# Kernel optimization log

Hardware: AMD Instinct MI355X
Metric: run time of the kernel (lower is better)

The kernel has to match this reference:

```python
"""One inference step of a hybrid decoder trunk (DEPTH layers, parallel head groups, Hymba-style).

Each layer:
  h = RMSNorm(x); proj = h @ w_in, whose columns are split between two head groups:
    (A) multi-scale causal pooling mixer: 4 channel groups with trailing windows 2/4/8/16
        (cumulative-sum form, mean over available positions minus the token itself),
        then a per-group linear map and a learned per-channel scale;
    (B) RWKV-7 time mixer: 16 heads of 64, token shift, data-dependent decay,
        generalised delta-rule matrix state S <- S diag(w) + (S a) b^T + v k^T, y = S r,
        per-head GroupNorm, r*k bonus term, output gate.
  x = x + concat(A, B) @ w_out
  x = x + SwiGLU(RMSNorm(x))
Final RMSNorm.

Inputs:
  x_prompt    (BATCH, SEQ, D_MODEL)          new sequences at positions 0..SEQ-1
  x_sample    (DEC_BATCH, DEC_SEQ, D_MODEL)  new tokens at positions PAST_LEN..PAST_LEN+DEC_SEQ-1
  state_pool  (DEPTH, DEC_BATCH, POOL_HIST, POOL_WIDTH)             last 15 pooling-mixer input rows
  state_shift (DEPTH, DEC_BATCH, SHIFT_WIDTH)                       last projected RWKV row (token shift)
  state_wkv   (DEPTH, DEC_BATCH, N_HEADS, HEAD_DIM, HEAD_DIM)       RWKV-7 matrix state [value, key]
  followed by the layer weights.
Outputs (tuple):
  y_prompt          (BATCH, SEQ, D_MODEL)
  y_sample          (DEC_BATCH, DEC_SEQ, D_MODEL)
  new_pool_prompt   (DEPTH, BATCH, POOL_HIST, POOL_WIDTH)
  new_shift_prompt  (DEPTH, BATCH, SHIFT_WIDTH)
  new_wkv_prompt    (DEPTH, BATCH, N_HEADS, HEAD_DIM, HEAD_DIM)
  new_pool_sample   (DEPTH, DEC_BATCH, POOL_HIST, POOL_WIDTH)
  new_shift_sample  (DEPTH, DEC_BATCH, SHIFT_WIDTH)
  new_wkv_sample    (DEPTH, DEC_BATCH, N_HEADS, HEAD_DIM, HEAD_DIM)
"""
import jax
import jax.numpy as jnp
from jax import lax

D_MODEL = 2048
BATCH = 4
SEQ = 2048
DEPTH = 1
DEC_BATCH = 128
DEC_SEQ = 1
PAST_LEN = 16384

MIX_WIDTH = D_MODEL
POOL_WIDTH = MIX_WIDTH // 2
RWKV_WIDTH = MIX_WIDTH - POOL_WIDTH
POOL_WINDOWS = (2, 4, 8, 16)
N_POOL_GROUPS = len(POOL_WINDOWS)
POOL_GROUP = POOL_WIDTH // N_POOL_GROUPS
POOL_HIST = max(POOL_WINDOWS) - 1
HEAD_DIM = 64
N_HEADS = RWKV_WIDTH // HEAD_DIM
DECAY_RANK = 64
AAA_RANK = 64
GATE_RANK = 160
SHIFT_WIDTH = 3 * RWKV_WIDTH + DECAY_RANK + AAA_RANK + GATE_RANK
PROJ_WIDTH = POOL_WIDTH + SHIFT_WIDTH
D_FF = ((8 * D_MODEL + 3 * 256 - 1) // (3 * 256)) * 256
RMS_EPS = 1e-6
GN_EPS = 64e-5
NORM_EPS_SQ = 1e-24


def rmsnorm(x, g):
    x32 = x.astype(jnp.float32)
    y = x32 * lax.rsqrt(jnp.mean(x32 * x32, axis=-1, keepdims=True) + RMS_EPS)
    return (y * g.astype(jnp.float32)).astype(x.dtype)


def pool_mixer(u, prev, start, w_pool, pool_scale):
    B, T, _ = u.shape
    full = jnp.concatenate([prev.astype(u.dtype), u], axis=1)
    cs = jnp.pad(jnp.cumsum(full.astype(jnp.float32), axis=1), ((0, 0), (1, 0), (0, 0)))
    pos = (start + jnp.arange(T)).astype(jnp.float32)
    end = POOL_HIST + 1
    means = []
    for g, w in enumerate(POOL_WINDOWS):
        c = slice(g * POOL_GROUP, (g + 1) * POOL_GROUP)
        s = cs[:, end:end + T, c] - cs[:, end - w:end - w + T, c]
        cnt = jnp.minimum(pos + 1.0, float(w))
        means.append(s / cnt[None, :, None])
    pooled = jnp.concatenate(means, axis=-1) - u.astype(jnp.float32)
    pooled = pooled.reshape(B, T, N_POOL_GROUPS, POOL_GROUP)
    out = jnp.einsum('btgc,gcd->btgd', pooled, w_pool.astype(jnp.float32))
    out = out.reshape(B, T, POOL_WIDTH) * pool_scale.astype(jnp.float32)
    return out, full[:, -POOL_HIST:]


def wkv_scan(state0, r, decay, k, v, aa, bb):
    def step(S, inp):
        r_t, w_t, k_t, v_t, a_t, b_t = inp
        Sa = jnp.einsum('bhvk,bhk->bhv', S, a_t)
        S = S * w_t[:, :, None, :] + Sa[..., None] * b_t[:, :, None, :] + v_t[..., None] * k_t[:, :, None, :]
        y = jnp.einsum('bhvk,bhk->bhv', S, r_t)
        return S, y
    xs = (jnp.moveaxis(r, 1, 0), jnp.moveaxis(decay, 1, 0), jnp.moveaxis(k, 1, 0),
          jnp.moveaxis(v, 1, 0), jnp.moveaxis(aa, 1, 0), jnp.moveaxis(bb, 1, 0))
    S, ys = lax.scan(step, state0, xs)
    return jnp.moveaxis(ys, 0, 1), S


def rwkv7_mixer(p, shift_prev, wkv_prev, mu_shift, w0, w2, a0, a2, g2, k_k, k_a, r_k, gn_w, gn_b):
    B, T, _ = p.shape
    C = RWKV_WIDTH
    f32 = jnp.float32
    p32 = p.astype(f32)
    p_prev = jnp.concatenate([shift_prev.astype(f32)[:, None, :], p32[:, :-1]], axis=1)
    pm = p32 + (p_prev - p32) * mu_shift.astype(f32)
    r = pm[..., :C]
    k = pm[..., C:2 * C]
    v = pm[..., 2 * C:3 * C]
    o = 3 * C
    wd = pm[..., o:o + DECAY_RANK]
    o = o + DECAY_RANK
    ad = pm[..., o:o + AAA_RANK]
    o = o + AAA_RANK
    gd = pm[..., o:o + GATE_RANK]
    w = -jax.nn.softplus(-(w0.astype(f32) + jnp.tanh(wd) @ w2.astype(f32))) - 0.5
    decay = jnp.exp(-jnp.exp(w))
    a = jax.nn.sigmoid(a0.astype(f32) + ad @ a2.astype(f32))
    gate = jax.nn.sigmoid(gd) @ g2.astype(f32)
    kk = (k * k_k.astype(f32)).reshape(B, T, N_HEADS, HEAD_DIM)
    kk = kk * lax.rsqrt(jnp.maximum(jnp.sum(kk * kk, axis=-1, keepdims=True), NORM_EPS_SQ))
    k = k * (1.0 + (a - 1.0) * k_a.astype(f32))
    rh = r.reshape(B, T, N_HEADS, HEAD_DIM)
    kh = k.reshape(B, T, N_HEADS, HEAD_DIM)
    vh = v.reshape(B, T, N_HEADS, HEAD_DIM)
    ah = a.reshape(B, T, N_HEADS, HEAD_DIM)
    dh = decay.reshape(B, T, N_HEADS, HEAD_DIM)
    y, wkv_new = wkv_scan(wkv_prev.astype(f32), rh, dh, kh, vh, -kk, kk * ah)
    mu = jnp.mean(y, axis=-1, keepdims=True)
    var = jnp.mean(jnp.square(y - mu), axis=-1, keepdims=True)
    yn = ((y - mu) * lax.rsqrt(var + GN_EPS)).reshape(B, T, C) * gn_w.astype(f32) + gn_b.astype(f32)
    bonus = jnp.sum(rh * kh * r_k.astype(f32), axis=-1, keepdims=True) * vh
    out = (yn + bonus.reshape(B, T, C)) * gate
    return out, p[:, -1], wkv_new


def mixer_block(x, pool_prev, shift_prev, wkv_prev, start, norm_mix, w_in, w_pool, pool_scale,
                mu_shift, w0, w2, a0, a2, g2, k_k, k_a, r_k, gn_w, gn_b, w_out):
    h = rmsnorm(x, norm_mix)
    proj = jnp.einsum('btd,de->bte', h, w_in)
    pool_out, pool_new = pool_mixer(proj[..., :POOL_WIDTH], pool_prev, start, w_pool, pool_scale)
    rwkv_out, shift_new, wkv_new = rwkv7_mixer(proj[..., POOL_WIDTH:], shift_prev, wkv_prev, mu_shift,
                                               w0, w2, a0, a2, g2, k_k, k_a, r_k, gn_w, gn_b)
    mix = jnp.concatenate([pool_out, rwkv_out], axis=-1).astype(x.dtype)
    x = x + jnp.einsum('btc,cd->btd', mix, w_out)
    return x, pool_new, shift_new, wkv_new.astype(wkv_prev.dtype)


def swiglu_ffn(x, norm_ffn, w_gate, w_up, w_down):
    h = rmsnorm(x, norm_ffn)
    u = jax.nn.silu(h @ w_gate) * (h @ w_up)
    return x + u @ w_down


def setup_inputs(seed: int = 0) -> dict:
    key = jax.random.key(seed)
    ks = list(jax.random.split(key, 32))

    def nrm(i, shape, scale):
        return scale * jax.random.normal(ks[i], shape, jnp.float32)

    C = RWKV_WIDTH
    n = jnp.arange(C, dtype=jnp.float32) / (C - 1)
    w0_base = -6.0 + 5.0 * n ** 0.85 + 0.5
    return {
        "x_prompt": nrm(0, (BATCH, SEQ, D_MODEL), 1.0),
        "x_sample": nrm(1, (DEC_BATCH, DEC_SEQ, D_MODEL), 1.0),
        "state_pool": nrm(2, (DEPTH, DEC_BATCH, POOL_HIST, POOL_WIDTH), 1.0),
        "state_shift": nrm(3, (DEPTH, DEC_BATCH, SHIFT_WIDTH), 1.0),
        "state_wkv": nrm(4, (DEPTH, DEC_BATCH, N_HEADS, HEAD_DIM, HEAD_DIM), 0.5),
        "norm_mix": 1.0 + nrm(5, (DEPTH, D_MODEL), 0.02),
        "w_in": nrm(6, (DEPTH, D_MODEL, PROJ_WIDTH), D_MODEL ** -0.5),
        "w_pool": nrm(7, (DEPTH, N_POOL_GROUPS, POOL_GROUP, POOL_GROUP), POOL_GROUP ** -0.5),
        "pool_scale": 1.0 + nrm(8, (DEPTH, POOL_WIDTH), 0.1),
        "mu_shift": jax.random.uniform(ks[9], (DEPTH, SHIFT_WIDTH), jnp.float32),
        "w0": w0_base[None, :] + nrm(10, (DEPTH, C), 0.1),
        "w2": nrm(11, (DEPTH, DECAY_RANK, C), 0.5 * DECAY_RANK ** -0.5),
        "a0": nrm(12, (DEPTH, C), 0.1),
        "a2": nrm(13, (DEPTH, AAA_RANK, C), AAA_RANK ** -0.5),
        "g2": nrm(14, (DEPTH, GATE_RANK, C), GATE_RANK ** -0.5),
        "k_k": 0.85 + nrm(15, (DEPTH, C), 0.02),
        "k_a": 1.0 + nrm(16, (DEPTH, C), 0.02),
        "r_k": nrm(17, (DEPTH, N_HEADS, HEAD_DIM), 0.1),
        "gn_w": 1.0 + nrm(18, (DEPTH, C), 0.02),
        "gn_b": nrm(19, (DEPTH, C), 0.02),
        "w_out": nrm(20, (DEPTH, MIX_WIDTH, D_MODEL), MIX_WIDTH ** -0.5),
        "norm_ffn": 1.0 + nrm(21, (DEPTH, D_MODEL), 0.02),
        "w_gate": nrm(22, (DEPTH, D_MODEL, D_FF), D_MODEL ** -0.5),
        "w_up": nrm(23, (DEPTH, D_MODEL, D_FF), D_MODEL ** -0.5),
        "w_down": nrm(24, (DEPTH, D_FF, D_MODEL), D_FF ** -0.5),
        "norm_final": 1.0 + nrm(25, (D_MODEL,), 0.02),
    }


def reference(x_prompt, x_sample, state_pool, state_shift, state_wkv, norm_mix, w_in, w_pool,
              pool_scale, mu_shift, w0, w2, a0, a2, g2, k_k, k_a, r_k, gn_w, gn_b, w_out,
              norm_ffn, w_gate, w_up, w_down, norm_final):
    def run_group(x, pool_st, shift_st, wkv_st, start):
        pools, shifts, wkvs = [], [], []
        for l in range(DEPTH):
            x, p_new, s_new, w_new = mixer_block(
                x, pool_st[l], shift_st[l], wkv_st[l], start, norm_mix[l], w_in[l], w_pool[l],
                pool_scale[l], mu_shift[l], w0[l], w2[l], a0[l], a2[l], g2[l], k_k[l], k_a[l],
                r_k[l], gn_w[l], gn_b[l], w_out[l])
            x = swiglu_ffn(x, norm_ffn[l], w_gate[l], w_up[l], w_down[l])
            pools.append(p_new)
            shifts.append(s_new)
            wkvs.append(w_new)
        return rmsnorm(x, norm_final), jnp.stack(pools), jnp.stack(shifts), jnp.stack(wkvs)

    B = x_prompt.shape[0]
    pool0 = jnp.zeros((DEPTH, B, POOL_HIST, POOL_WIDTH), x_prompt.dtype)
    shift0 = jnp.zeros((DEPTH, B, SHIFT_WIDTH), x_prompt.dtype)
    wkv0 = jnp.zeros((DEPTH, B, N_HEADS, HEAD_DIM, HEAD_DIM), state_wkv.dtype)
    y_prompt, new_pool_prompt, new_shift_prompt, new_wkv_prompt = run_group(x_prompt, pool0, shift0, wkv0, 0)
    y_sample, new_pool_sample, new_shift_sample, new_wkv_sample = run_group(
        x_sample, state_pool, state_shift, state_wkv, PAST_LEN)
    return (y_prompt, y_sample, new_pool_prompt, new_shift_prompt, new_wkv_prompt,
            new_pool_sample, new_shift_sample, new_wkv_sample)
```

## Files before the change

### kernel.hip

```cpp
#include <hip/hip_runtime.h>
#include <hip/hip_cooperative_groups.h>
#include <cstdio>
namespace cg = cooperative_groups;

#define LAS __attribute__((address_space(3)))
typedef unsigned short bf16_t;
typedef short bf16x8 __attribute__((ext_vector_type(8)));
typedef float f32x4 __attribute__((ext_vector_type(4)));
typedef float f32x2 __attribute__((ext_vector_type(2)));
typedef unsigned u32x4 __attribute__((ext_vector_type(4)));
typedef unsigned u32x2 __attribute__((ext_vector_type(2)));

constexpr int D = 2048, TT = 2048, MPR = 8192, MSA = 128, MV = 8320, MPAD = 8448;
constexpr int PW = 1024, SW = 3360, PJ = 4384, PJP = 4608, DFF = 5632, CW = 1024, NH = 16;
constexpr int NTHR = 512, LDS_BYTES = 131072 + 16, LDS_ST_OFF = 131072;
constexpr float RMS_EPS = 1e-6f, GN_EPS = 64e-5f;

constexpr size_t WS_WIN = 0;
constexpr size_t WS_WOUT = WS_WIN + (size_t)PJP * D * 2;
constexpr size_t WS_WGU = WS_WOUT + (size_t)D * D * 2;
constexpr size_t WS_WDN = WS_WGU + (size_t)2 * DFF * D * 2;
constexpr size_t WS_WPOOL = WS_WDN + (size_t)D * DFF * 2;
constexpr size_t WS_WLORA = WS_WPOOL + (size_t)4 * 256 * 256 * 2;
constexpr size_t WS_R1 = WS_WLORA + (size_t)3 * 1024 * 256 * 2;
constexpr size_t WS_PROJ = WS_R1 + (size_t)MPAD * D * 2;
constexpr size_t WS_A = WS_PROJ + (size_t)MPAD * PJP * 2;
constexpr size_t WS_GATE = WS_A + (size_t)MPAD * CW * 2;
constexpr size_t WS_MIX = WS_GATE + (size_t)MPAD * CW * 2;
constexpr size_t WS_ROWSQ = WS_MIX + (size_t)MPAD * D * 2;
constexpr size_t WS_BONUS = WS_ROWSQ + (size_t)2 * MPAD * 4;
constexpr size_t WS_BAR = WS_BONUS + (size_t)MV * NH * 4;
constexpr size_t WS_END = WS_BAR + 16384;
static_assert((size_t)MPAD * DFF * 2 <= (WS_MIX - WS_PROJ), "U must fit in proj+a+gate");
constexpr size_t R1_POOLED = 0, R1_L = (size_t)MPAD * PW * 2;
constexpr int KS6 = 8, KS8 = 11;
static_assert((size_t)KS6 * MSA * D * 4 <= (size_t)MPAD * CW * 2 && (size_t)KS8 * MSA * D * 4 <= (size_t)MPAD * D * 2, "partial buffers alias WS_A / WS_R1");

constexpr size_t OUT_Y = 0;
constexpr size_t OUT_POOLP = (size_t)MV * D;
constexpr size_t OUT_SHIFTP = OUT_POOLP + (size_t)4 * 15 * PW;
constexpr size_t OUT_WKVP = OUT_SHIFTP + (size_t)4 * SW;
constexpr size_t OUT_POOLS = OUT_WKVP + (size_t)4 * NH * 64 * 64;
constexpr size_t OUT_SHIFTS = OUT_POOLS + (size_t)MSA * 15 * PW;
constexpr size_t OUT_WKVS = OUT_SHIFTS + (size_t)MSA * SW;
constexpr size_t SCR_Y = 0;
constexpr size_t SCR_DEC = (size_t)MPR * CW;
static_assert(SCR_DEC + (size_t)MV * CW <= OUT_POOLP, "scratch must fit in the y region");

struct Params { const float* in[26]; float* out; unsigned char* ws; int multi; int phase; };

__device__ __forceinline__ float bf2f(unsigned b) { return __uint_as_float(b << 16); }
__device__ __forceinline__ unsigned f2bf(float f) { unsigned u = __float_as_uint(f); u += 0x7FFFu + ((u >> 16) & 1u); return u >> 16; }
__device__ __forceinline__ unsigned pk_bf16(float lo, float hi) { unsigned r; asm volatile("v_cvt_pk_bf16_f32 %0, %1, %2" : "=v"(r) : "v"(lo), "v"(hi)); return r; }
template <int CTRL> __device__ __forceinline__ float dpp(float x) { return __int_as_float(__builtin_amdgcn_update_dpp(0, __float_as_int(x), CTRL, 0xF, 0xF, true)); }
__device__ __forceinline__ float red16(float x) {
    x += dpp<0x128>(x); x += dpp<0x124>(x); x += dpp<0x4E>(x); x += dpp<0xB1>(x); return x;
}
__device__ __forceinline__ float wsum(float x) { x = red16(x); x += __shfl_xor(x, 16); x += __shfl_xor(x, 32); return x; }
__device__ __forceinline__ float fma_(float a, float b, float c) { float d; asm("v_fma_f32 %0, %1, %2, %3" : "=v"(d) : "v"(a), "v"(b), "v"(c)); return d; }
__device__ __forceinline__ f32x2 pkmul_(f32x2 a, f32x2 b) { f32x2 d; asm("v_pk_mul_f32 %0, %1, %2" : "=v"(d) : "v"(a), "v"(b)); return d; }
__device__ __forceinline__ f32x2 pkfma_(f32x2 a, f32x2 b, f32x2 c) { f32x2 d; asm("v_pk_fma_f32 %0, %1, %2, %3" : "=v"(d) : "v"(a), "v"(b), "v"(c)); return d; }
__device__ __forceinline__ f32x2 pkfma_b(f32x2 a, f32x2 s, f32x2 c) { f32x2 d; asm("v_pk_fma_f32 %0, %1, %2, %3 op_sel_hi:[1,0,1]" : "=v"(d) : "v"(a), "v"(s), "v"(c)); return d; }
__device__ __forceinline__ f32x2 lo2(f32x4 v) { return __builtin_shufflevector(v, v, 0, 1); }
__device__ __forceinline__ f32x2 hi2(f32x4 v) { return __builtin_shufflevector(v, v, 2, 3); }
__device__ __forceinline__ float mul_(float a, float b) { float d; asm("v_mul_f32 %0, %1, %2" : "=v"(d) : "v"(a), "v"(b)); return d; }
__device__ __forceinline__ float sigmoidf_(float x) { return 1.0f / (1.0f + __expf(-x)); }

#define WG_BAR() do { asm volatile("s_waitcnt lgkmcnt(0)" ::: "memory"); __builtin_amdgcn_s_barrier(); asm volatile("" ::: "memory"); } while (0)

#define XB_TMO      128
#define XB_XCNT(j)  (256  + 64 * (j))
#define XB_XSUB(j)  (1280 + 64 * (j))
#define XB_XGEN(j)  (2304 + 64 * (j))
// ... 68 lines not shown
        __builtin_amdgcn_fence(__ATOMIC_RELEASE, "agent");
        asm volatile("s_waitcnt vmcnt(0)" ::: "memory");
        __hip_atomic_fetch_add(ctr, 1u, __ATOMIC_RELAXED, __HIP_MEMORY_SCOPE_AGENT);
        while (__hip_atomic_load(ctr, __ATOMIC_RELAXED, __HIP_MEMORY_SCOPE_AGENT) < target) __builtin_amdgcn_s_sleep(4);
        __builtin_amdgcn_fence(__ATOMIC_ACQUIRE, "agent");
        asm volatile("s_waitcnt vmcnt(0)" ::: "memory");
    }
    __syncthreads();
}

namespace pg8 {
constexpr int BM = 256, BK = 64, HALF = 128, HTB = HALF * BK * 2, NXCD = 8, WGM = 8;
__device__ __forceinline__ int lds_byte(int r, int c) { const int st = (r >> 4) * 2 + (c >> 5), rr = r & 15, cc = c & 31, ob = rr * 64 + cc * 2; return st * 1024 + (ob ^ (((ob >> 9) & 1) << 5)); }
__device__ __forceinline__ void stage_rc(int b, int& R, int& C) { const int st = b / 1024, sb = b % 1024, swz = sb ^ (((sb >> 9) & 1) << 5); R = (st >> 1) * 16 + swz / 64; C = (st & 1) * 32 + (swz % 64) / 2; }
__device__ __forceinline__ int perm32(int rho) { const int n = rho >> 4, i = rho & 15; return 8 * (i >> 2) + 4 * n + (i & 3); }
struct Unit { int pm, pn, ks, koff; };
struct Gemm { const bf16_t* A; const bf16_t* Bt; int lda, ldb, K; };
struct StaticOrder {
    int nM, nN, nwg, G, c;
    __device__ void init(int M, int N, int G_, int c_) { nM = M / BM; nN = N / BM; nwg = nM * nN; G = G_; c = c_; }
    __device__ bool next(int i, Unit& u) const {
        const long L = (long)i * G + c; if (L >= nwg) return false;
        int wgid = (int)L; { const int q = nwg / NXCD, r = nwg % NXCD, xcd = wgid % NXCD, off = wgid / NXCD; wgid = (xcd < r ? xcd * (q + 1) : r * (q + 1) + (xcd - r) * q) + off; }
        const int nig = WGM * nN, gid = wgid / nig, fm = gid * WGM, gsz = (nM - fm) < WGM ? (nM - fm) : WGM;
        u.pm = fm + ((wgid % nig) % gsz); u.pn = (wgid % nig) / gsz; u.ks = 0; u.koff = 0; return true;
    }
};
struct SplitKOrder {
    int nN, nks, pm, kchunk, G, c;
    __device__ bool next(int i, Unit& u) const { const long L = (long)i * G + c; if (L >= (long)nN * nks) return false;
        u.pm = pm; u.pn = (int)(L % nN); u.ks = (int)(L / nN); u.koff = u.ks * kchunk; return true; }
};

template <class Epi, class Sched>
__device__ __forceinline__ void gemm_phase(LAS unsigned char* lds, const Gemm g, const Sched& S, const Epi& E) {
    const int tid = threadIdx.x, wid = __builtin_amdgcn_readfirstlane(tid >> 6), lane = tid & 63, wr = wid >> 2, wc = wid & 3, fr = lane & 15, fq = lane >> 4;
    const int K = g.K, nt = K / BK;
    unsigned voffA[2], voffB[2];
#pragma unroll
    for (int i = 0; i < 2; ++i) { int R, C; stage_rc(tid * 16 + i * 8192, R, C); const int Rb = Epi::PERM ? ((R & ~31) + perm32(R & 31)) : R;
        voffA[i] = (unsigned)(R * g.lda + C) * 2u; voffB[i] = (unsigned)(Rb * g.ldb + C) * 2u; }
    const size_t kstep = (size_t)(BK * 2);
    const size_t hstepA = (size_t)HALF * g.lda * 2, hstepB = (size_t)HALF * g.ldb * 2;
    const size_t tstepA = 2 * hstepA, tstepB = 2 * hstepB;
    const unsigned ldsw = (unsigned)wid * 1024u;
    const int aoff = lds_byte(wr * 64 + fr, fq * 8), boff = lds_byte(wc * 32 + fr, fq * 8);
#define PG8_SA(b, h) (((b) * 2 + (h)) * HTB)
#define PG8_SB(b, h) ((4 + (b) * 2 + (h)) * HTB)
// ... 7 lines not shown
#define PG8_WAIT_L(n) asm volatile("s_waitcnt lgkmcnt(" #n ")" ::: "memory")
#define PG8_BAR __builtin_amdgcn_s_barrier()
#define PG8_SCHED __builtin_amdgcn_sched_barrier(0)
    Unit cur, nxt; int ui = 0;
    if (!S.next(0, cur)) return;
    f32x4 acc[2][2][4][2];
#pragma unroll
    for (int a = 0; a < 2; ++a)
#pragma unroll
        for (int b = 0; b < 2; ++b)
#pragma unroll
            for (int m = 0; m < 4; ++m)
#pragma unroll
                for (int n = 0; n < 2; ++n) acc[a][b][m][n] = (f32x4){0.f, 0.f, 0.f, 0.f};
    bf16x8 At[4][2], B0[2][2], B1[2][2];
    const char* cA = (const char*)g.A + (size_t)cur.pm * tstepA + (size_t)cur.koff * 2; const char* cB = (const char*)g.Bt + (size_t)cur.pn * tstepB + (size_t)cur.koff * 2;
    PG8_STAGE(PG8_SB(0, 0), cB, voffB); PG8_STAGE(PG8_SA(0, 0), cA, voffA); PG8_STAGE(PG8_SB(0, 1), cB + hstepB, voffB); PG8_STAGE(PG8_SA(0, 1), cA + hstepA, voffA);
    if (wr == 1) PG8_BAR;
    PG8_WAIT_V(4); PG8_BAR;
    PG8_STAGE(PG8_SB(1, 0), cB + kstep, voffB); PG8_STAGE(PG8_SA(1, 0), cA + kstep, voffA); PG8_STAGE(PG8_SB(1, 1), cB + hstepB + kstep, voffB);
    PG8_WAIT_V(6); PG8_BAR;
    for (;;) {
        const bool has_next = S.next(ui + 1, nxt);
        const char* nA = has_next ? (const char*)g.A + (size_t)nxt.pm * tstepA + (size_t)nxt.koff * 2 : cA; const char* nB = has_next ? (const char*)g.Bt + (size_t)nxt.pn * tstepB + (size_t)nxt.koff * 2 : cB;
#pragma clang loop unroll(disable)
        for (int t = 0; t < nt; t += 2) {
            const bool last = (t == nt - 2);
            const char* a1 = cA + (size_t)(t + 1) * kstep;
            const char* a2 = last ? nA : cA + (size_t)(t + 2) * kstep; const char* b2 = last ? nB : cB + (size_t)(t + 2) * kstep;
            const char* a3 = a2 + kstep; const char* b3 = b2 + kstep;
            PG8_LDB(B0, 0, 0); PG8_SCHED; PG8_LDA(At, 0, 0); PG8_STAGE(PG8_SA(1, 1), a1 + hstepA, voffA);
            PG8_WAIT_L(8); PG8_BAR; PG8_WAIT_L(0); PG8_MMA(0, 0, At, B0); PG8_BAR; PG8_SCHED;
            PG8_LDB(B1, 0, 1); PG8_STAGE(PG8_SB(0, 0), b2, voffB);
            PG8_BAR; PG8_WAIT_L(0); PG8_MMA(0, 1, At, B1); PG8_BAR;
            PG8_LDA(At, 0, 1); PG8_STAGE(PG8_SA(0, 0), a2, voffA);
            PG8_BAR; PG8_WAIT_L(0); PG8_MMA(1, 0, At, B0); PG8_BAR; PG8_SCHED;
            PG8_STAGE(PG8_SB(0, 1), b2 + hstepB, voffB);
            PG8_WAIT_V(6); PG8_BAR; PG8_MMA(1, 1, At, B1); PG8_BAR;
            PG8_LDB(B0, 1, 0); PG8_SCHED; PG8_LDA(At, 1, 0); PG8_STAGE(PG8_SA(0, 1), a2 + hstepA, voffA);
// ... 50 lines not shown
#pragma unroll
                for (int m = 0; m < 4; ++m) {
                    f32x4 v0 = acc[ai][bj][m][0], v1 = acc[ai][bj][m][1];
                    if (MODE == 0) { v0 = v0 * s0; v1 = v1 * s1; }
                    else {
#pragma unroll
                        for (int j = 0; j < 4; ++j) { v0[j] = sigmoidf_(v0[j] + s0[j]); v1[j] = sigmoidf_(v1[j] + s1[j]); } }
                    u32x4 w; w.x = pk_bf16(v0[0], v0[1]); w.y = pk_bf16(v0[2], v0[3]); w.z = pk_bf16(v1[0], v1[1]); w.w = pk_bf16(v1[2], v1[3]);
                    *(u32x4*)(O + (size_t)(row0 + ai * 128 + m * 16) * ldc + c) = w;
                }
        }
    }
};
struct EpiP3 {
    static constexpr bool PERM = true;
    int mode; bf16_t* Ob; float* Of; int ldc, coff; const float* vec;
    __device__ __forceinline__ void operator()(const f32x4 (&acc)[2][2][4][2], const Unit& u, int wr, int wc, int fr, int fq) const {
        const int row0 = u.pm * 256 + wr * 64 + fr, col0 = coff + u.pn * 256 + wc * 32 + 8 * fq;
#pragma unroll
        for (int bj = 0; bj < 2; ++bj) {
            const int c = col0 + bj * 128;
            const f32x4 one = (f32x4){1.f, 1.f, 1.f, 1.f};
            const f32x4 s0 = vec ? *(const f32x4*)(vec + c) : one, s1 = vec ? *(const f32x4*)(vec + c + 4) : one;
#pragma unroll
            for (int ai = 0; ai < 2; ++ai)
#pragma unroll
                for (int m = 0; m < 4; ++m) {
                    const int row = row0 + ai * 128 + m * 16;
                    f32x4 v0 = acc[ai][bj][m][0], v1 = acc[ai][bj][m][1];
                    if (mode == 0) { v0 = v0 * s0; v1 = v1 * s1; }
                    else if (mode == 1) {
#pragma unroll
                        for (int j = 0; j < 4; ++j) { v0[j] = sigmoidf_(v0[j] + s0[j]); v1[j] = sigmoidf_(v1[j] + s1[j]); } }
// ... 153 lines not shown
        const int t = t0 - (W - 1) + j;
        raw[j] = *(const unsigned*)(proj + (size_t)(b * TT + (t < 0 ? 0 : t)) * PJP + c);
    }
#pragma unroll
    for (int j = 0; j < 15 + W; ++j) {
        const int t = t0 - (W - 1) + j; const float zm = t < 0 ? 0.f : 1.f;
        ux[j] = bf2f(raw[j] & 0xffffu) * zm; uy[j] = bf2f(raw[j] >> 16) * zm;
    }
#pragma unroll
    for (int i = 0; i < 16; ++i) {
        const int t = t0 + i; float sx = 0.f, sy = 0.f;
#pragma unroll
        for (int j = 0; j < W; ++j) { sx += ux[i + j]; sy += uy[i + j]; }
        const float inv = 1.0f / (float)(t + 1 < W ? t + 1 : W);
        const float px = sx * inv - ux[i + W - 1], py = sy * inv - uy[i + W - 1];
        *(unsigned*)(pooled + (size_t)(b * TT + t) * PW + c) = pk_bf16(px, py);
    }
}

__global__ void __launch_bounds__(NTHR) hymba_fwd(Params P) {
    extern __shared__ __attribute__((aligned(16))) unsigned char lds_raw[];
    LAS unsigned char* lds = (LAS unsigned char*)lds_raw;
    const int G = gridDim.x, bid = blockIdx.x, gthreads = G * NTHR, gwaves = G * 8;
#define PHASE_IDS int tid = threadIdx.x; asm volatile("" : "+v"(tid)); const int lane = tid & 63, wave = tid >> 6, gtid = bid * NTHR + tid, gwave = bid * 8 + wave; (void)lane; (void)wave; (void)gtid; (void)gwave;
    unsigned char* ws = P.ws; float* out = P.out;
    const float* x_prompt = P.in[0]; const float* x_sample = P.in[1]; const float* state_pool = P.in[2]; const float* state_shift = P.in[3]; const float* state_wkv = P.in[4];
    const float* norm_mix = P.in[5]; const float* w_in = P.in[6]; const float* w_pool = P.in[7]; const float* pool_scale = P.in[8]; const float* mu_shift = P.in[9];
    const float* w0 = P.in[10]; const float* w2 = P.in[11]; const float* a0 = P.in[12]; const float* a2 = P.in[13]; const float* g2 = P.in[14];
    const float* k_k = P.in[15]; const float* k_a = P.in[16]; const float* r_k = P.in[17]; const float* gn_w = P.in[18]; const float* gn_b = P.in[19];
    const float* w_out = P.in[20]; const float* norm_ffn = P.in[21]; const float* w_gate = P.in[22]; const float* w_up = P.in[23]; const float* w_down = P.in[24]; const float* norm_final = P.in[25];
    bf16_t* WinT = (bf16_t*)(ws + WS_WIN); bf16_t* WoutT = (bf16_t*)(ws + WS_WOUT); bf16_t* WguT = (bf16_t*)(ws + WS_WGU); bf16_t* WdnT = (bf16_t*)(ws + WS_WDN);
    bf16_t* WpoolT = (bf16_t*)(ws + WS_WPOOL); bf16_t* WloraT = (bf16_t*)(ws + WS_WLORA);
    bf16_t* Hb = (bf16_t*)(ws + WS_R1); bf16_t* Pooled = (bf16_t*)(ws + WS_R1 + R1_POOLED); bf16_t* Lb = (bf16_t*)(ws + WS_R1 + R1_L); bf16_t* H2 = (bf16_t*)(ws + WS_R1);
    bf16_t* Proj = (bf16_t*)(ws + WS_PROJ); bf16_t* Ub = (bf16_t*)(ws + WS_PROJ); bf16_t* Ab = (bf16_t*)(ws + WS_A); bf16_t* Gb = (bf16_t*)(ws + WS_GATE);
    bf16_t* Mix = (bf16_t*)(ws + WS_MIX); float* rowsq1 = (float*)(ws + WS_ROWSQ); float* Bonus = (float*)(ws + WS_BONUS);
    unsigned* barctr = (unsigned*)(ws + WS_BAR);
    float* Yb = out + SCR_Y; float* Dec = out + SCR_DEC;
    float* Part6 = (float*)(ws + WS_A);
    float* Part8 = (float*)(ws + WS_R1);
    { LAS unsigned* st0 = (LAS unsigned*)(lds + LDS_ST_OFF); if (threadIdx.x < 2) st0[threadIdx.x] = 0u; }
    __syncthreads();
    const XcdBarrier xbar = xcd_barrier_post(barctr, (volatile LAS unsigned*)(lds + LDS_ST_OFF));
#ifndef P3SEL
#define P3SEL 15
#endif
#ifndef PHASE_MASK
#define PHASE_MASK 0x3ff
#endif
// ... 31 lines not shown
    if (P.multi == 2) cg::this_grid().sync();
    SEAM();

    if (IN(1)) {
        PHASE_IDS
        pg8::Gemm g{Hb, WinT, D, D, D}; pg8::StaticOrder S; S.init(MPAD, PJP, G, bid);
        EpiBf16<0> E{Proj, PJP, 0, nullptr};
        pg8::gemm_phase(lds, g, S, E);
    }
    SEAM();

    if (IN(2)) {
        PHASE_IDS
        for (int rb = bid; rb < MPR / 16; rb += G) {
            const int b = rb >> 7, t0 = (rb & 127) * 16, c = tid * 2, gq = tid >> 7;
            if (gq == 0) pool_block_prompt<2>(Proj, Pooled, b, t0, c);
            else if (gq == 1) pool_block_prompt<4>(Proj, Pooled, b, t0, c);
            else if (gq == 2) pool_block_prompt<8>(Proj, Pooled, b, t0, c);
            else pool_block_prompt<16>(Proj, Pooled, b, t0, c);
        }
        for (int b = bid; b < MSA; b += G) {
            const int c = tid * 2, W = 2 << (tid >> 7);
            const unsigned v = *(const unsigned*)(Proj + (size_t)(MPR + b) * PJP + c); const float ux = bf2f(v & 0xffffu), uy = bf2f(v >> 16);
            f32x2 pr[15];
#pragma unroll
            for (int j = 0; j < 15; ++j) pr[j] = *(const f32x2*)(state_pool + ((size_t)b * 15 + j) * PW + c);
            float sx = ux, sy = uy;
#pragma unroll
            for (int j = 1; j < 16; ++j) { const float mk = j < W ? 1.f : 0.f; sx += pr[15 - j][0] * mk; sy += pr[15 - j][1] * mk; }
            const float inv = 1.0f / (float)W;
            *(unsigned*)(Pooled + (size_t)(MPR + b) * PW + c) = pk_bf16(sx * inv - ux, sy * inv - uy);
            float* np = out + OUT_POOLS + (size_t)b * 15 * PW;
#pragma unroll
            for (int j = 0; j < 14; ++j) *(f32x2*)(np + (size_t)j * PW + c) = pr[j + 1];
            *(f32x2*)(np + (size_t)14 * PW + c) = (f32x2){ux, uy};
        }
        {
            constexpr int NIT = MV * 144;
            for (int base = gtid; base < NIT; base += 5 * gthreads) {
                unsigned cv[5], pv[5]; f32x2 mu[5]; int mm[5], cpo[5], sg[5], pcs[5]; bool val[5];
#pragma unroll
                for (int u = 0; u < 5; ++u) {
                    const int idx = base + u * gthreads; val[u] = idx < NIT; const int id2 = val[u] ? idx : 0;
                    const int m = id2 / 144, jp = id2 - m * 144, seg = jp < 32 ? 0 : (jp < 64 ? 1 : 2);
                    const int j = (jp - (seg == 0 ? 0 : (seg == 1 ? 32 : 64))) * 2, pc = (seg == 0 ? 3072 : (seg == 1 ? 3136 : 3200)) + j;
                    mm[u] = m; sg[u] = seg; cpo[u] = seg * 256 + j; pcs[u] = pc;
                    const int mprev = (m >= MPR || (m & (TT - 1)) == 0) ? m : m - 1;
                    cv[u] = *(const unsigned*)(Proj + (size_t)m * PJP + PW + pc);
                    pv[u] = *(const unsigned*)(Proj + (size_t)mprev * PJP + PW + pc);
                    mu[u] = *(const f32x2*)(mu_shift + pc);
                }
#pragma unroll
                for (int u = 0; u < 5; ++u) {
                    const int m = mm[u]; const float cx = bf2f(cv[u] & 0xffffu), cy = bf2f(cv[u] >> 16);
                    const float fm = (m & (TT - 1)) == 0 ? 0.f : 1.f;
                    float px = bf2f(pv[u] & 0xffffu) * fm, py = bf2f(pv[u] >> 16) * fm;
                    if (m >= MPR) { const f32x2 p = *(const f32x2*)(state_shift + (size_t)(m - MPR) * SW + pcs[u]); px = p[0]; py = p[1]; }
                    float vx = cx + (px - cx) * mu[u][0], vy = cy + (py - cy) * mu[u][1];
                    if (sg[u] == 0) { vx = tanhf(vx); vy = tanhf(vy); } else if (sg[u] == 2) { vx = sigmoidf_(vx); vy = sigmoidf_(vy); }
                    if (val[u]) *(unsigned*)(Lb + (size_t)m * 768 + cpo[u]) = pk_bf16(vx, vy);
                }
            }
        }
        for (int i = gtid; i < 4 * SW; i += gthreads) { const int b = i / SW, j = i - b * SW; out[OUT_SHIFTP + i] = bf2f(Proj[(size_t)(b * TT + TT - 1) * PJP + PW + j]); }
        for (int i = gtid; i < MSA * SW / 2; i += gthreads) { const int b = i / (SW / 2), j = (i - b * (SW / 2)) * 2; const unsigned v = *(const unsigned*)(Proj + (size_t)(MPR + b) * PJP + PW + j);
            *(f32x2*)(out + OUT_SHIFTS + (size_t)b * SW + j) = (f32x2){bf2f(v & 0xffffu), bf2f(v >> 16)}; }
        for (int i = gtid; i < 4 * 15 * PW; i += gthreads) { const int b = i / (15 * PW), r = i - b * 15 * PW, j = r / PW, c = r - j * PW; out[OUT_POOLP + i] = bf2f(Proj[(size_t)(b * TT + TT - 15 + j) * PJP + c]); }
    }
    SEAM();

    if (IN(3)) {
        PHASE_IDS
#pragma clang loop unroll(disable)
        for (int job = 0; job < 7; ++job) {
            const bool pool = job < 4; const int sgm = job - 4;
            pg8::Gemm g{pool ? Pooled + job * 256 : Lb + sgm * 256, pool ? WpoolT + (size_t)job * 65536 : WloraT + (size_t)sgm * CW * 256, pool ? PW : 768, 256, 256};
            const int rot = pool ? job * 33 : (sgm == 0 ? 132 : (sgm == 1 ? 8 : 140));
            pg8::StaticOrder S; S.init(MPAD, pool ? 256 : CW, G, (bid + G - rot % G) % G);
            EpiP3 E{pool ? 0 : (sgm == 0 ? 2 : (sgm == 1 ? 1 : 0)), pool ? Mix : (sgm == 1 ? Ab : Gb), Dec, pool ? D : CW, pool ? job * 256 : 0,
                    pool ? pool_scale : (sgm == 0 ? w0 : (sgm == 1 ? a0 : (const float*)nullptr))};
            pg8::gemm_phase(lds, g, S, E);
        }
    }
    SEAM();

    if (IN(4)) {
        PHASE_IDS
        LAS float* ldf = (LAS float*)lds;
        constexpr int REC = 392, TB = 16, NPS = TB / 4;
        for (int unit = bid; unit < 256; unit += G) {
            const int s = unit >> 2, b = s >> 4, h = s & 15, q = unit & 3;
            const int wv = __builtin_amdgcn_readfirstlane(tid >> 6);
            if (wv < 2) {
              const int crow = wv * 8 + (lane >> 3), kq = lane & 7; const bool first8 = kq == 0;
              f32x2 S2[4];
#pragma unroll
              for (int e = 0; e < 4; ++e) S2[e] = (f32x2){0.f, 0.f};
              const LAS float* recq0 = ldf + kq * 8; const LAS float* recv0 = ldf + 320 + q * 16 + crow;
              float* yp = Yb + (size_t)(b * TT + 7 - kq) * CW + h * 64 + q * 16 + crow;
              WG_BAR();
              for (int blk = 0; blk < TT / TB; ++blk) {
                    const int bo = (blk & 1) * (TB * REC);
                    const LAS float* recq = recq0 + bo; const LAS float* recv = recv0 + bo; const LAS float* recs = ldf + bo + 384;
                    f32x4 av0 = *(const LAS f32x4*)(recq), av1 = *(const LAS f32x4*)(recq + 4), bv0 = *(const LAS f32x4*)(recq + 64), bv1 = *(const LAS f32x4*)(recq + 68);
                    f32x4 dw0 = *(const LAS f32x4*)(recq + 128), dw1 = *(const LAS f32x4*)(recq + 132), kt0 = *(const LAS f32x4*)(recq + 192), kt1 = *(const LAS f32x4*)(recq + 196);
                    f32x4 wr0 = *(const LAS f32x4*)(recq + 256), wr1 = *(const LAS f32x4*)(recq + 260);
                    float vv = recv[0]; f32x2 sc = *(const LAS f32x2*)(recs);
                    float yacc = 0.f;
#pragma unroll
                    for (int st = 0; st < TB; ++st) {
                        const f32x4 a0 = av0, a1 = av1, b0 = bv0, b1 = bv1, d0 = dw0, d1 = dw1, k0 = kt0, k1 = kt1, w0_ = wr0, w1_ = wr1; const float vv_ = vv; const f32x2 sc_ = sc;
                        if (st + 1 < TB) {
                            const int o = (st + 1) * REC;
                            av0 = *(const LAS f32x4*)(recq + o); av1 = *(const LAS f32x4*)(recq + o + 4); bv0 = *(const LAS f32x4*)(recq + o + 64); bv1 = *(const LAS f32x4*)(recq + o + 68);
                            dw0 = *(const LAS f32x4*)(recq + o + 128); dw1 = *(const LAS f32x4*)(recq + o + 132); kt0 = *(const LAS f32x4*)(recq + o + 192); kt1 = *(const LAS f32x4*)(recq + o + 196);
                            wr0 = *(const LAS f32x4*)(recq + o + 256); wr1 = *(const LAS f32x4*)(recq + o + 260);
                            vv = recv[o]; sc = *(const LAS f32x2*)(recs + o);
                        }
                        const f32x2 pa = pkfma_(S2[3], hi2(a1), pkfma_(S2[2], lo2(a1), pkfma_(S2[1], hi2(a0), pkmul_(S2[0], lo2(a0)))));
                        const f32x2 py = pkfma_(S2[3], hi2(w1_), pkfma_(S2[2], lo2(w1_), pkfma_(S2[1], hi2(w0_), pkmul_(S2[0], lo2(w0_)))));
                        float da = pa[0] + pa[1], dy = py[0] + py[1];
                        da = red8(da); dy = red8(dy);
                        const float y = dy + da * sc_[0] + vv_ * sc_[1];
                        { f32x2 dab, vvb; dab[0] = da; dab[1] = da; vvb[0] = vv_; vvb[1] = vv_;
                          S2[0] = pkfma_b(lo2(k0), vvb, pkfma_b(lo2(b0), dab, pkmul_(S2[0], lo2(d0)))); S2[1] = pkfma_b(hi2(k0), vvb, pkfma_b(hi2(b0), dab, pkmul_(S2[1], hi2(d0))));
                          S2[2] = pkfma_b(lo2(k1), vvb, pkfma_b(lo2(b1), dab, pkmul_(S2[2], lo2(d1)))); S2[3] = pkfma_b(hi2(k1), vvb, pkfma_b(hi2(b1), dab, pkmul_(S2[3], hi2(d1)))); }
                        const float sh = __int_as_float(__builtin_amdgcn_update_dpp(__float_as_int(y), __float_as_int(yacc), 0x111, 0xF, 0xF, false));
                        yacc = first8 ? y : sh;
                        if ((st & 7) == 7) yp[(size_t)(blk * TB + (st - 7)) * CW] = yacc;
                        asm volatile("" ::: "memory");
                    }
                    WG_BAR();
              }
              float* so = out + OUT_WKVP + ((size_t)(b * NH + h) * 64 + q * 16 + crow) * 64 + kq * 8;
              *(f32x4*)so = (f32x4){S2[0][0], S2[0][1], S2[1][0], S2[1][1]}; *(f32x4*)(so + 4) = (f32x4){S2[2][0], S2[2][1], S2[3][0], S2[3][1]};
            } else if (wv == 4 || wv == 5) {
              constexpr int CT_PER = 5632, CT_ALL = 3 * CT_PER;
              float cvv[32]; int ctile = unit * 2 + (wv - 4), cph = 0;
#define CONV_LOAD16(P0_) do { if (ctile < CT_ALL) { const int m_ = ctile / CT_PER, r_ = ctile - m_ * CT_PER; const float* sp_; unsigned ld_; \
                    if (m_ < 2) { sp_ = (m_ == 0 ? w_gate : w_up) + (size_t)((r_ / 88) * 32) * DFF + (r_ % 88) * 64; ld_ = DFF; } \
                    else { sp_ = w_down + (size_t)((r_ >> 5) * 32) * D + (r_ & 31) * 64; ld_ = D; } \
                    _Pragma("unroll") for (int j_ = (P0_); j_ < (P0_) + 16; ++j_) cvv[j_] = sp_[(unsigned)j_ * ld_ + lane]; } } while (0)
#define CONV_STORE() do { if (ctile < CT_ALL) { const int m_ = ctile / CT_PER, r_ = ctile - m_ * CT_PER; bf16_t* dp_; \
                    if (m_ < 2) { const int k0_ = (r_ / 88) * 32, n_ = (r_ % 88) * 64 + lane; dp_ = WguT + (size_t)((n_ >> 7) * 256 + (m_ == 1 ? 128 : 0) + (n_ & 127)) * D + k0_; } \
                    else { const int k0_ = (r_ >> 5) * 32, n_ = (r_ & 31) * 64 + lane; dp_ = WdnT + (size_t)n_ * DFF + k0_; } \
                    _Pragma("unroll") for (int q8_ = 0; q8_ < 4; ++q8_) { u32x4 w_; w_.x = pk_bf16(cvv[q8_ * 8 + 0], cvv[q8_ * 8 + 1]); w_.y = pk_bf16(cvv[q8_ * 8 + 2], cvv[q8_ * 8 + 3]); \
                        w_.z = pk_bf16(cvv[q8_ * 8 + 4], cvv[q8_ * 8 + 5]); w_.w = pk_bf16(cvv[q8_ * 8 + 6], cvv[q8_ * 8 + 7]); *(u32x4*)(dp_ + q8_ * 8) = w_; } \
                    ctile += 512; } } while (0)
// ... 230 lines not shown
```

Measured before the change: 1.349 ms.

## Merge phase-3 GEMM jobs into one scheduled pass and deepen recurrence LDS prefetch

Pooled and LoRA inputs now share one strided buffer, so the seven separate phase-3 GEMM jobs become a single gemm_phase with a combined 16x33 tile order and a per-tile epilogue that picks the destination. This removes six pipeline drains and the per-job setup. The RWKV recurrence wave now prefetches LDS operands two steps ahead behind a sched_barrier and runs at raised wave priority. wsum uses DPP row broadcasts plus readlane in place of shuffles. Together these add register pressure in the recurrence and extra branching in the epilogue.

```diff
diff --git a/kernel.hip b/kernel.hip
--- a/kernel.hip
+++ b/kernel.hip
@@ -32,7 +32,8 @@
 constexpr size_t WS_BAR = WS_BONUS + (size_t)MV * NH * 4;
 constexpr size_t WS_END = WS_BAR + 16384;
 static_assert((size_t)MPAD * DFF * 2 <= (WS_MIX - WS_PROJ), "U must fit in proj+a+gate");
-constexpr size_t R1_POOLED = 0, R1_L = (size_t)MPAD * PW * 2;
+constexpr int XLD = 1792;
+static_assert((size_t)MPAD * XLD * 2 <= (size_t)MPAD * D * 2, "X fits in WS_R1");
 constexpr int KS6 = 8, KS8 = 11;
 static_assert((size_t)KS6 * MSA * D * 4 <= (size_t)MPAD * CW * 2 && (size_t)KS8 * MSA * D * 4 <= (size_t)MPAD * D * 2, "partial buffers alias WS_A / WS_R1");
 
@@ -56,7 +57,12 @@
 __device__ __forceinline__ float red16(float x) {
     x += dpp<0x128>(x); x += dpp<0x124>(x); x += dpp<0x4E>(x); x += dpp<0xB1>(x); return x;
 }
-__device__ __forceinline__ float wsum(float x) { x = red16(x); x += __shfl_xor(x, 16); x += __shfl_xor(x, 32); return x; }
+__device__ __forceinline__ float wsum(float x) {
+    x = red16(x);
+    x += __int_as_float(__builtin_amdgcn_update_dpp(0, __float_as_int(x), 0x142, 0xA, 0xF, false));
+    x += __int_as_float(__builtin_amdgcn_update_dpp(0, __float_as_int(x), 0x143, 0xC, 0xF, false));
+    return __int_as_float(__builtin_amdgcn_readlane(__float_as_int(x), 63));
+}
 __device__ __forceinline__ float fma_(float a, float b, float c) { float d; asm("v_fma_f32 %0, %1, %2, %3" : "=v"(d) : "v"(a), "v"(b), "v"(c)); return d; }
 __device__ __forceinline__ f32x2 pkmul_(f32x2 a, f32x2 b) { f32x2 d; asm("v_pk_mul_f32 %0, %1, %2" : "=v"(d) : "v"(a), "v"(b)); return d; }
 __device__ __forceinline__ f32x2 pkfma_(f32x2 a, f32x2 b, f32x2 c) { f32x2 d; asm("v_pk_fma_f32 %0, %1, %2, %3" : "=v"(d) : "v"(a), "v"(b), "v"(c)); return d; }
@@ -155,7 +161,7 @@
 __device__ __forceinline__ int lds_byte(int r, int c) { const int st = (r >> 4) * 2 + (c >> 5), rr = r & 15, cc = c & 31, ob = rr * 64 + cc * 2; return st * 1024 + (ob ^ (((ob >> 9) & 1) << 5)); }
 __device__ __forceinline__ void stage_rc(int b, int& R, int& C) { const int st = b / 1024, sb = b % 1024, swz = sb ^ (((sb >> 9) & 1) << 5); R = (st >> 1) * 16 + swz / 64; C = (st & 1) * 32 + (swz % 64) / 2; }
 __device__ __forceinline__ int perm32(int rho) { const int n = rho >> 4, i = rho & 15; return 8 * (i >> 2) + 4 * n + (i & 3); }
-struct Unit { int pm, pn, ks, koff; };
+struct Unit { int pm, pn, ks, koffA, koffB; };
 struct Gemm { const bf16_t* A; const bf16_t* Bt; int lda, ldb, K; };
 struct StaticOrder {
     int nM, nN, nwg, G, c;
@@ -164,15 +170,20 @@
         const long L = (long)i * G + c; if (L >= nwg) return false;
         int wgid = (int)L; { const int q = nwg / NXCD, r = nwg % NXCD, xcd = wgid % NXCD, off = wgid / NXCD; wgid = (xcd < r ? xcd * (q + 1) : r * (q + 1) + (xcd - r) * q) + off; }
         const int nig = WGM * nN, gid = wgid / nig, fm = gid * WGM, gsz = (nM - fm) < WGM ? (nM - fm) : WGM;
-        u.pm = fm + ((wgid % nig) % gsz); u.pn = (wgid % nig) / gsz; u.ks = 0; u.koff = 0; return true;
+        u.pm = fm + ((wgid % nig) % gsz); u.pn = (wgid % nig) / gsz; u.ks = 0; u.koffA = 0; u.koffB = 0; return true;
     }
 };
 struct SplitKOrder {
     int nN, nks, pm, kchunk, G, c;
     __device__ bool next(int i, Unit& u) const { const long L = (long)i * G + c; if (L >= (long)nN * nks) return false;
-        u.pm = pm; u.pn = (int)(L % nN); u.ks = (int)(L / nN); u.koff = u.ks * kchunk; return true; }
-};
-
+        u.pm = pm; u.pn = (int)(L % nN); u.ks = (int)(L / nN); u.koffA = u.ks * kchunk; u.koffB = u.koffA; return true; }
+};
+
+struct P3Order {
+    int G, c;
+    __device__ bool next(int i, Unit& u) const { const int L = i * G + c; if (L >= 16 * 33) return false;
+        u.pn = L / 33; u.pm = L - u.pn * 33; u.ks = 0; u.koffB = 0; u.koffA = u.pn < 4 ? u.pn * 256 : 1024 + ((u.pn - 4) >> 2) * 256; return true; }
+};
 template <class Epi, class Sched>
 __device__ __forceinline__ void gemm_phase(LAS unsigned char* lds, const Gemm g, const Sched& S, const Epi& E) {
     const int tid = threadIdx.x, wid = __builtin_amdgcn_readfirstlane(tid >> 6), lane = tid & 63, wr = wid >> 2, wc = wid & 3, fr = lane & 15, fq = lane >> 4;
@@ -210,7 +221,7 @@
 #pragma unroll
                 for (int n = 0; n < 2; ++n) acc[a][b][m][n] = (f32x4){0.f, 0.f, 0.f, 0.f};
     bf16x8 At[4][2], B0[2][2], B1[2][2];
-    const char* cA = (const char*)g.A + (size_t)cur.pm * tstepA + (size_t)cur.koff * 2; const char* cB = (const char*)g.Bt + (size_t)cur.pn * tstepB + (size_t)cur.koff * 2;
+    const char* cA = (const char*)g.A + (size_t)cur.pm * tstepA + (size_t)cur.koffA * 2; const char* cB = (const char*)g.Bt + (size_t)cur.pn * tstepB + (size_t)cur.koffB * 2;
     PG8_STAGE(PG8_SB(0, 0), cB, voffB); PG8_STAGE(PG8_SA(0, 0), cA, voffA); PG8_STAGE(PG8_SB(0, 1), cB + hstepB, voffB); PG8_STAGE(PG8_SA(0, 1), cA + hstepA, voffA);
     if (wr == 1) PG8_BAR;
     PG8_WAIT_V(4); PG8_BAR;
@@ -218,7 +229,7 @@
     PG8_WAIT_V(6); PG8_BAR;
     for (;;) {
         const bool has_next = S.next(ui + 1, nxt);
-        const char* nA = has_next ? (const char*)g.A + (size_t)nxt.pm * tstepA + (size_t)nxt.koff * 2 : cA; const char* nB = has_next ? (const char*)g.Bt + (size_t)nxt.pn * tstepB + (size_t)nxt.koff * 2 : cB;
+        const char* nA = has_next ? (const char*)g.A + (size_t)nxt.pm * tstepA + (size_t)nxt.koffA * 2 : cA; const char* nB = has_next ? (const char*)g.Bt + (size_t)nxt.pn * tstepB + (size_t)nxt.koffB * 2 : cB;
 #pragma clang loop unroll(disable)
         for (int t = 0; t < nt; t += 2) {
             const bool last = (t == nt - 2);
@@ -299,9 +310,15 @@
 };
 struct EpiP3 {
     static constexpr bool PERM = true;
-    int mode; bf16_t* Ob; float* Of; int ldc, coff; const float* vec;
+    bf16_t* MixO; float* DecO; bf16_t* AO; bf16_t* GO; const float* pscale; const float* w0v; const float* a0v;
     __device__ __forceinline__ void operator()(const f32x4 (&acc)[2][2][4][2], const Unit& u, int wr, int wc, int fr, int fq) const {
-        const int row0 = u.pm * 256 + wr * 64 + fr, col0 = coff + u.pn * 256 + wc * 32 + 8 * fq;
+        const bool pool = u.pn < 4; const int sgm = (u.pn - 4) >> 2;
+        const int mode = pool ? 0 : (sgm == 0 ? 2 : (sgm == 1 ? 1 : 0)), ldc = pool ? D : CW;
+        bf16_t* o0 = MixO; bf16_t* o1 = AO; bf16_t* o2 = GO; const float* v0 = pscale; const float* v1 = w0v; const float* v2 = a0v;
+        asm volatile("" : "+s"(o0), "+s"(o1), "+s"(o2), "+s"(v0), "+s"(v1), "+s"(v2));
+        bf16_t* Ob = pool ? o0 : (sgm == 1 ? o1 : o2); float* Of = DecO;
+        const float* vec = pool ? v0 : (sgm == 0 ? v1 : (sgm == 1 ? v2 : (const float*)nullptr));
+        const int row0 = u.pm * 256 + wr * 64 + fr, col0 = (pool ? u.pn * 256 : ((u.pn - 4) & 3) * 256) + wc * 32 + 8 * fq;
 #pragma unroll
         for (int bj = 0; bj < 2; ++bj) {
             const int c = col0 + bj * 128;
@@ -485,7 +502,7 @@
         for (int j = 0; j < W; ++j) { sx += ux[i + j]; sy += uy[i + j]; }
         const float inv = 1.0f / (float)(t + 1 < W ? t + 1 : W);
         const float px = sx * inv - ux[i + W - 1], py = sy * inv - uy[i + W - 1];
-        *(unsigned*)(pooled + (size_t)(b * TT + t) * PW + c) = pk_bf16(px, py);
+        *(unsigned*)(pooled + (size_t)(b * TT + t) * XLD + c) = pk_bf16(px, py);
     }
 }
 
@@ -502,7 +519,7 @@
     const float* w_out = P.in[20]; const float* norm_ffn = P.in[21]; const float* w_gate = P.in[22]; const float* w_up = P.in[23]; const float* w_down = P.in[24]; const float* norm_final = P.in[25];
     bf16_t* WinT = (bf16_t*)(ws + WS_WIN); bf16_t* WoutT = (bf16_t*)(ws + WS_WOUT); bf16_t* WguT = (bf16_t*)(ws + WS_WGU); bf16_t* WdnT = (bf16_t*)(ws + WS_WDN);
     bf16_t* WpoolT = (bf16_t*)(ws + WS_WPOOL); bf16_t* WloraT = (bf16_t*)(ws + WS_WLORA);
-    bf16_t* Hb = (bf16_t*)(ws + WS_R1); bf16_t* Pooled = (bf16_t*)(ws + WS_R1 + R1_POOLED); bf16_t* Lb = (bf16_t*)(ws + WS_R1 + R1_L); bf16_t* H2 = (bf16_t*)(ws + WS_R1);
+    bf16_t* Hb = (bf16_t*)(ws + WS_R1); bf16_t* Xb = (bf16_t*)(ws + WS_R1); bf16_t* H2 = (bf16_t*)(ws + WS_R1);
     bf16_t* Proj = (bf16_t*)(ws + WS_PROJ); bf16_t* Ub = (bf16_t*)(ws + WS_PROJ); bf16_t* Ab = (bf16_t*)(ws + WS_A); bf16_t* Gb = (bf16_t*)(ws + WS_GATE);
     bf16_t* Mix = (bf16_t*)(ws + WS_MIX); float* rowsq1 = (float*)(ws + WS_ROWSQ); float* Bonus = (float*)(ws + WS_BONUS);
     unsigned* barctr = (unsigned*)(ws + WS_BAR);
@@ -564,10 +581,10 @@
         PHASE_IDS
         for (int rb = bid; rb < MPR / 16; rb += G) {
             const int b = rb >> 7, t0 = (rb & 127) * 16, c = tid * 2, gq = tid >> 7;
-            if (gq == 0) pool_block_prompt<2>(Proj, Pooled, b, t0, c);
-            else if (gq == 1) pool_block_prompt<4>(Proj, Pooled, b, t0, c);
-            else if (gq == 2) pool_block_prompt<8>(Proj, Pooled, b, t0, c);
-            else pool_block_prompt<16>(Proj, Pooled, b, t0, c);
+            if (gq == 0) pool_block_prompt<2>(Proj, Xb, b, t0, c);
+            else if (gq == 1) pool_block_prompt<4>(Proj, Xb, b, t0, c);
+            else if (gq == 2) pool_block_prompt<8>(Proj, Xb, b, t0, c);
+            else pool_block_prompt<16>(Proj, Xb, b, t0, c);
         }
         for (int b = bid; b < MSA; b += G) {
             const int c = tid * 2, W = 2 << (tid >> 7);
@@ -579,7 +596,7 @@
 #pragma unroll
             for (int j = 1; j < 16; ++j) { const float mk = j < W ? 1.f : 0.f; sx += pr[15 - j][0] * mk; sy += pr[15 - j][1] * mk; }
             const float inv = 1.0f / (float)W;
-            *(unsigned*)(Pooled + (size_t)(MPR + b) * PW + c) = pk_bf16(sx * inv - ux, sy * inv - uy);
+            *(unsigned*)(Xb + (size_t)(MPR + b) * XLD + c) = pk_bf16(sx * inv - ux, sy * inv - uy);
             float* np = out + OUT_POOLS + (size_t)b * 15 * PW;
 #pragma unroll
             for (int j = 0; j < 14; ++j) *(f32x2*)(np + (size_t)j * PW + c) = pr[j + 1];
@@ -608,7 +625,7 @@
                     if (m >= MPR) { const f32x2 p = *(const f32x2*)(state_shift + (size_t)(m - MPR) * SW + pcs[u]); px = p[0]; py = p[1]; }
                     float vx = cx + (px - cx) * mu[u][0], vy = cy + (py - cy) * mu[u][1];
                     if (sg[u] == 0) { vx = tanhf(vx); vy = tanhf(vy); } else if (sg[u] == 2) { vx = sigmoidf_(vx); vy = sigmoidf_(vy); }
-                    if (val[u]) *(unsigned*)(Lb + (size_t)m * 768 + cpo[u]) = pk_bf16(vx, vy);
+                    if (val[u]) *(unsigned*)(Xb + (size_t)m * XLD + 1024 + cpo[u]) = pk_bf16(vx, vy);
                 }
             }
         }
@@ -621,16 +638,8 @@
 
     if (IN(3)) {
         PHASE_IDS
-#pragma clang loop unroll(disable)
-        for (int job = 0; job < 7; ++job) {
-            const bool pool = job < 4; const int sgm = job - 4;
-            pg8::Gemm g{pool ? Pooled + job * 256 : Lb + sgm * 256, pool ? WpoolT + (size_t)job * 65536 : WloraT + (size_t)sgm * CW * 256, pool ? PW : 768, 256, 256};
-            const int rot = pool ? job * 33 : (sgm == 0 ? 132 : (sgm == 1 ? 8 : 140));
-            pg8::StaticOrder S; S.init(MPAD, pool ? 256 : CW, G, (bid + G - rot % G) % G);
-            EpiP3 E{pool ? 0 : (sgm == 0 ? 2 : (sgm == 1 ? 1 : 0)), pool ? Mix : (sgm == 1 ? Ab : Gb), Dec, pool ? D : CW, pool ? job * 256 : 0,
-                    pool ? pool_scale : (sgm == 0 ? w0 : (sgm == 1 ? a0 : (const float*)nullptr))};
-            pg8::gemm_phase(lds, g, S, E);
-        }
+        { pg8::Gemm g{Xb, WpoolT, XLD, 256, 256}; pg8::P3Order S{G, bid};
+          EpiP3 E{Mix, Dec, Ab, Gb, pool_scale, w0, a0}; pg8::gemm_phase(lds, g, S, E); }
     }
     SEAM();
 
@@ -648,25 +657,24 @@
               for (int e = 0; e < 4; ++e) S2[e] = (f32x2){0.f, 0.f};
               const LAS float* recq0 = ldf + kq * 8; const LAS float* recv0 = ldf + 320 + q * 16 + crow;
               float* yp = Yb + (size_t)(b * TT + 7 - kq) * CW + h * 64 + q * 16 + crow;
+              __builtin_amdgcn_s_setprio(3);
               WG_BAR();
               for (int blk = 0; blk < TT / TB; ++blk) {
                     const int bo = (blk & 1) * (TB * REC);
                     const LAS float* recq = recq0 + bo; const LAS float* recv = recv0 + bo; const LAS float* recs = ldf + bo + 384;
-                    f32x4 av0 = *(const LAS f32x4*)(recq), av1 = *(const LAS f32x4*)(recq + 4), bv0 = *(const LAS f32x4*)(recq + 64), bv1 = *(const LAS f32x4*)(recq + 68);
-                    f32x4 dw0 = *(const LAS f32x4*)(recq + 128), dw1 = *(const LAS f32x4*)(recq + 132), kt0 = *(const LAS f32x4*)(recq + 192), kt1 = *(const LAS f32x4*)(recq + 196);
-                    f32x4 wr0 = *(const LAS f32x4*)(recq + 256), wr1 = *(const LAS f32x4*)(recq + 260);
-                    float vv = recv[0]; f32x2 sc = *(const LAS f32x2*)(recs);
+#define LDSTEP(o_, A0, A1, B0, B1, D0, D1, K0, K1, W0, W1, VV, SC) do { A0 = *(const LAS f32x4*)(recq + (o_)); A1 = *(const LAS f32x4*)(recq + (o_) + 4); B0 = *(const LAS f32x4*)(recq + (o_) + 64); B1 = *(const LAS f32x4*)(recq + (o_) + 68); \
+                        D0 = *(const LAS f32x4*)(recq + (o_) + 128); D1 = *(const LAS f32x4*)(recq + (o_) + 132); K0 = *(const LAS f32x4*)(recq + (o_) + 192); K1 = *(const LAS f32x4*)(recq + (o_) + 196); \
+                        W0 = *(const LAS f32x4*)(recq + (o_) + 256); W1 = *(const LAS f32x4*)(recq + (o_) + 260); VV = recv[(o_)]; SC = *(const LAS f32x2*)(recs + (o_)); } while (0)
+                    f32x4 av0, av1, bv0, bv1, dw0, dw1, kt0, kt1, wr0, wr1; float vv; f32x2 sc;
+                    f32x4 nav0, nav1, nbv0, nbv1, ndw0, ndw1, nkt0, nkt1, nwr0, nwr1; float nvv; f32x2 nsc;
+                    f32x4 a0, a1, b0, b1, d0, d1, k0, k1, w0_, w1_; float vv_; f32x2 sc_;
+                    LDSTEP(0, a0, a1, b0, b1, d0, d1, k0, k1, w0_, w1_, vv_, sc_);
+                    LDSTEP(REC, av0, av1, bv0, bv1, dw0, dw1, kt0, kt1, wr0, wr1, vv, sc);
                     float yacc = 0.f;
 #pragma unroll
                     for (int st = 0; st < TB; ++st) {
-                        const f32x4 a0 = av0, a1 = av1, b0 = bv0, b1 = bv1, d0 = dw0, d1 = dw1, k0 = kt0, k1 = kt1, w0_ = wr0, w1_ = wr1; const float vv_ = vv; const f32x2 sc_ = sc;
-                        if (st + 1 < TB) {
-                            const int o = (st + 1) * REC;
-                            av0 = *(const LAS f32x4*)(recq + o); av1 = *(const LAS f32x4*)(recq + o + 4); bv0 = *(const LAS f32x4*)(recq + o + 64); bv1 = *(const LAS f32x4*)(recq + o + 68);
-                            dw0 = *(const LAS f32x4*)(recq + o + 128); dw1 = *(const LAS f32x4*)(recq + o + 132); kt0 = *(const LAS f32x4*)(recq + o + 192); kt1 = *(const LAS f32x4*)(recq + o + 196);
-                            wr0 = *(const LAS f32x4*)(recq + o + 256); wr1 = *(const LAS f32x4*)(recq + o + 260);
-                            vv = recv[o]; sc = *(const LAS f32x2*)(recs + o);
-                        }
+                        if (st + 2 < TB) LDSTEP((st + 2) * REC, nav0, nav1, nbv0, nbv1, ndw0, ndw1, nkt0, nkt1, nwr0, nwr1, nvv, nsc);
+                        __builtin_amdgcn_sched_barrier(0);
                         const f32x2 pa = pkfma_(S2[3], hi2(a1), pkfma_(S2[2], lo2(a1), pkfma_(S2[1], hi2(a0), pkmul_(S2[0], lo2(a0)))));
                         const f32x2 py = pkfma_(S2[3], hi2(w1_), pkfma_(S2[2], lo2(w1_), pkfma_(S2[1], hi2(w0_), pkmul_(S2[0], lo2(w0_)))));
                         float da = pa[0] + pa[1], dy = py[0] + py[1];
@@ -678,10 +686,14 @@
                         const float sh = __int_as_float(__builtin_amdgcn_update_dpp(__float_as_int(y), __float_as_int(yacc), 0x111, 0xF, 0xF, false));
                         yacc = first8 ? y : sh;
                         if ((st & 7) == 7) yp[(size_t)(blk * TB + (st - 7)) * CW] = yacc;
+                        a0 = av0; a1 = av1; b0 = bv0; b1 = bv1; d0 = dw0; d1 = dw1; k0 = kt0; k1 = kt1; w0_ = wr0; w1_ = wr1; vv_ = vv; sc_ = sc;
+                        av0 = nav0; av1 = nav1; bv0 = nbv0; bv1 = nbv1; dw0 = ndw0; dw1 = ndw1; kt0 = nkt0; kt1 = nkt1; wr0 = nwr0; wr1 = nwr1; vv = nvv; sc = nsc;
                         asm volatile("" ::: "memory");
                     }
+#undef LDSTEP
                     WG_BAR();
               }
+              __builtin_amdgcn_s_setprio(0);
               float* so = out + OUT_WKVP + ((size_t)(b * NH + h) * 64 + q * 16 + crow) * 64 + kq * 8;
               *(f32x4*)so = (f32x4){S2[0][0], S2[0][1], S2[1][0], S2[1][1]}; *(f32x4*)(so + 4) = (f32x4){S2[2][0], S2[2][1], S2[3][0], S2[3][1]};
             } else if (wv == 4 || wv == 5) {
```

Result: no change. 1.326 ms (-1.7%).
